# Performance work log

Measured on AMD Instinct MI355X. Metric: run time of the kernel, lower is better.

Reference implementation:

```python
import jax
import jax.numpy as jnp
from jax import lax
import numpy as np

D_MODEL = 1024
BATCH = 16
SEQ = 2048
DEPTH = 2

D_MIX = D_MODEL
N_GROUPS = 4
GROUP_WIDTH = D_MIX // N_GROUPS
A_HEADS = 4
A_DK = GROUP_WIDTH // A_HEADS
A_DV = GROUP_WIDTH // A_HEADS
A_CHUNK = 16
LB_FLOOR = 1e-30
B_HEADS = 4
B_Q_LORA = 256
B_KV_LORA = 128
B_NOPE = 64
B_ROPE = 32
B_V = GROUP_WIDTH // B_HEADS
ROPE_THETA = 10000.0
C_HEADS = 4
C_HEAD_DIM = GROUP_WIDTH // C_HEADS
FOX_GATE_BIAS = 3.0
D_GROUPS = 4
D_GROUP_DIM = GROUP_WIDTH // D_GROUPS
D_CHUNK = 128
Q_BLOCK = 128
D_FF = 2816
N_MOD = 9
ALPHA = (2 * DEPTH) ** 0.25
BETA = (8 * DEPTH) ** -0.25
LN_EPS = 1e-5
RMS_EPS = 1e-6
MIX_SPLIT_SIZES = (GROUP_WIDTH, GROUP_WIDTH, GROUP_WIDTH, GROUP_WIDTH,
                   B_Q_LORA, B_KV_LORA, B_ROPE,
                   GROUP_WIDTH, GROUP_WIDTH, GROUP_WIDTH, C_HEADS,
                   GROUP_WIDTH, GROUP_WIDTH)
MIX_IN_COLS = sum(MIX_SPLIT_SIZES)


def layer_norm(x, g, b):
    xf = x.astype(jnp.float32)
    mu = jnp.mean(xf, axis=-1, keepdims=True)
    var = jnp.mean(jnp.square(xf - mu), axis=-1, keepdims=True)
    return ((xf - mu) * lax.rsqrt(var + LN_EPS)).astype(x.dtype) * g + b


def rms_norm(x, g):
    xf = x.astype(jnp.float32)
    return (xf * lax.rsqrt(jnp.mean(xf * xf, axis=-1, keepdims=True) + RMS_EPS)).astype(x.dtype) * g


def swiglu_ffn(h, w_in, w_out):
    gate, up = jnp.split(h @ w_in, 2, axis=-1)
    return (jax.nn.silu(gate) * up) @ w_out


def rope(x, pos):
    half = x.shape[-1] // 2
    inv_freq = ROPE_THETA ** (-jnp.arange(half, dtype=jnp.float32) / half)
    ang = pos.astype(jnp.float32)[:, None] * inv_freq[None, :]
    cos = jnp.cos(ang)[None, :, None, :].astype(x.dtype)
    sin = jnp.sin(ang)[None, :, None, :].astype(x.dtype)
    x1, x2 = x[..., :half], x[..., half:]
    return jnp.concatenate([x1 * cos - x2 * sin, x1 * sin + x2 * cos], axis=-1)


def causal_softmax_attention(q, k, v, cum_log_f=None):
    b, s, h, dk = q.shape
    dv = v.shape[-1]
    n_blocks = s // Q_BLOCK
    scale = dk ** -0.5
    k_pos = jnp.arange(s)
    cum_t = None if cum_log_f is None else jnp.swapaxes(cum_log_f, 1, 2)

    def one_block(i):
        start = i * Q_BLOCK
        q_i = lax.dynamic_slice_in_dim(q, start, Q_BLOCK, axis=1)
        logits = jnp.einsum('bqhd,bkhd->bhqk', q_i, k,
                            preferred_element_type=jnp.float32) * scale
        if cum_t is not None:
            f_i = lax.dynamic_slice_in_dim(cum_t, start, Q_BLOCK, axis=2)
            logits = logits + (f_i[..., :, None] - cum_t[..., None, :])
        q_pos = start + jnp.arange(Q_BLOCK)
        logits = jnp.where(k_pos[None, :] <= q_pos[:, None], logits, -jnp.inf)
        p = jax.nn.softmax(logits, axis=-1).astype(v.dtype)
        return jnp.einsum('bhqk,bkhd->bqhd', p, v)

    out = lax.map(one_block, jnp.arange(n_blocks))
    return jnp.moveaxis(out, 0, 1).reshape(b, s, h * dv)


def hgrn2_mixer(q, f_logit, inp, g_out, lb, norm_g):
    b, s, _ = q.shape
    dt = q.dtype
    n_chunks = s // A_CHUNK
    lbf = lb.astype(jnp.float32)
    log_f = jnp.logaddexp(jnp.log(jnp.maximum(lbf, LB_FLOOR)),
                          jnp.log1p(-lbf) + jax.nn.log_sigmoid(f_logit.astype(jnp.float32)))
    k = -jnp.expm1(log_f)
    qf = jax.nn.silu(q.astype(jnp.float32))
    shp_k = (b, n_chunks, A_CHUNK, A_HEADS, A_DK)
    qf, k, log_f = qf.reshape(shp_k), k.reshape(shp_k), log_f.reshape(shp_k)
    v = inp.astype(jnp.float32).reshape(b, n_chunks, A_CHUNK, A_HEADS, A_DV)
    G = jnp.cumsum(log_f, axis=2)
    G_last = G[:, :, -1:]
    causal = jnp.tril(jnp.ones((A_CHUNK, A_CHUNK), dtype=bool))[None, None, :, :, None, None]
    rel = jnp.where(causal, G[:, :, :, None] - G[:, :, None, :], -jnp.inf)
    decay = jnp.exp(rel)
    scores = jnp.einsum('bctha,bcsha,bctsha->bchts', qf, k, decay)
    o_intra = jnp.einsum('bchts,bcshv->bcthv', scores, v)
    q_dec = qf * jnp.exp(G)
    k_to_end = k * jnp.exp(G_last - G)
    chunk_kv = jnp.einsum('bcsha,bcshv->cbhav', k_to_end, v)
    chunk_decay = jnp.transpose(jnp.exp(G_last[:, :, 0]), (1, 0, 2, 3))

    def step(state, xs):
        dec, kv = xs
        return dec[..., None] * state + kv, state

    state0 = jnp.zeros((b, A_HEADS, A_DK, A_DV), jnp.float32)
    _, state_in = lax.scan(step, state0, (chunk_decay, chunk_kv))
    o_inter = jnp.einsum('bctha,cbhav->bcthv', q_dec, state_in)
    o = (o_intra + o_inter).reshape(b, s, A_HEADS, A_DV)
    o = rms_norm(o, norm_g.astype(jnp.float32).reshape(A_HEADS, A_DV)).reshape(b, s, GROUP_WIDTH)
    return (o * jax.nn.silu(g_out.astype(jnp.float32))).astype(dt)


def mla_mixer(c_q, c_kv, k_rope, q_norm_g, kv_norm_g, w_uq, w_ukv, pos):
    b, s, _ = c_q.shape
    q = (rms_norm(c_q, q_norm_g) @ w_uq).reshape(b, s, B_HEADS, B_NOPE + B_ROPE)
    q_nope, q_rope = q[..., :B_NOPE], q[..., B_NOPE:]
    kv = (rms_norm(c_kv, kv_norm_g) @ w_ukv).reshape(b, s, B_HEADS, B_NOPE + B_V)
    k_nope, v = kv[..., :B_NOPE], kv[..., B_NOPE:]
    k_r = rope(k_rope[:, :, None, :], pos)
    q = jnp.concatenate([q_nope, rope(q_rope, pos)], axis=-1)
    k = jnp.concatenate([k_nope, jnp.broadcast_to(k_r, (b, s, B_HEADS, B_ROPE))], axis=-1)
    return causal_softmax_attention(q, k, v)


def fox_mixer(q, k, v, f_logit, b_f):
    b, s, _ = q.shape
    shp = (b, s, C_HEADS, C_HEAD_DIM)
    log_f = jax.nn.log_sigmoid(f_logit.astype(jnp.float32) + b_f.astype(jnp.float32))
    cum = jnp.cumsum(log_f, axis=1)
    return causal_softmax_attention(q.reshape(shp), k.reshape(shp), v.reshape(shp), cum)


def gmlp_mixer(u, v, ln_g, ln_b, w_s, b_s):
    b, s, _ = u.shape
    n_chunks = s // D_CHUNK
    u = jax.nn.gelu(u)
    v = layer_norm(jax.nn.gelu(v), ln_g, ln_b).reshape(b, n_chunks, D_CHUNK, D_GROUPS, D_GROUP_DIM)
    causal = jnp.tril(jnp.ones((D_CHUNK, D_CHUNK), dtype=bool))
    w = jnp.where(causal, w_s, 0.0)
    mixed = jnp.einsum('gts,bcsgd->bctgd', w, v) + jnp.swapaxes(b_s, 0, 1)[:, :, None]
    return u * mixed.reshape(b, s, GROUP_WIDTH)


def hybrid_token_mixer(h, w_in, w_out, lb, hgrn_norm_g, mla_q_norm_g, mla_kv_norm_g,
                       mla_w_uq, mla_w_ukv, fox_b_f, gmlp_ln_g, gmlp_ln_b, gmlp_w_s, gmlp_b_s):
    split_idx = [int(i) for i in np.cumsum(MIX_SPLIT_SIZES)[:-1]]
    proj = h @ w_in
    (a_q, a_f, a_i, a_g, b_cq, b_ckv, b_kr,
     c_q, c_k, c_v, c_f, d_u, d_v) = jnp.split(proj, split_idx, axis=-1)
    pos = jnp.arange(h.shape[1])
    o_a = hgrn2_mixer(a_q, a_f, a_i, a_g, lb, hgrn_norm_g)
    o_b = mla_mixer(b_cq, b_ckv, b_kr, mla_q_norm_g, mla_kv_norm_g, mla_w_uq, mla_w_ukv, pos)
    o_c = fox_mixer(c_q, c_k, c_v, c_f, fox_b_f)
    o_d = gmlp_mixer(d_u, d_v, gmlp_ln_g, gmlp_ln_b, gmlp_w_s, gmlp_b_s)
    return jnp.concatenate([o_a, o_b.astype(h.dtype), o_c.astype(h.dtype), o_d], axis=-1) @ w_out


def setup_inputs(seed: int = 0) -> dict:
    key = jax.random.key(seed)
    ks = jax.random.split(key, 23)
    L = DEPTH

    def nrm(k, shape, scale):
        return scale * jax.random.normal(k, shape, jnp.float32)

    return {
        'x': nrm(ks[0], (BATCH, SEQ, D_MODEL), 1.0),
        'c': nrm(ks[1], (BATCH, D_MODEL), 1.0),
        'ada_w': nrm(ks[2], (L, D_MODEL, N_MOD * D_MODEL), 0.1 * D_MODEL ** -0.5),
        'ada_b': nrm(ks[3], (L, N_MOD * D_MODEL), 0.01),
        'ln_g': 1.0 + nrm(ks[4], (L, 3, D_MODEL), 0.02),
        'ln_b': nrm(ks[5], (L, 3, D_MODEL), 0.02),
        'ffn1_w_in': nrm(ks[6], (L, D_MODEL, 2 * D_FF), D_MODEL ** -0.5),
        'ffn1_w_out': nrm(ks[7], (L, D_FF, D_MODEL), BETA * D_FF ** -0.5),
        'ffn2_w_in': nrm(ks[8], (L, D_MODEL, 2 * D_FF), D_MODEL ** -0.5),
        'ffn2_w_out': nrm(ks[9], (L, D_FF, D_MODEL), BETA * D_FF ** -0.5),
        'mix_w_in': nrm(ks[10], (L, D_MODEL, MIX_IN_COLS), D_MODEL ** -0.5),
        'mix_w_out': nrm(ks[11], (L, D_MIX, D_MODEL), BETA * D_MIX ** -0.5),
        'hgrn_lb_logits': nrm(ks[12], (L, GROUP_WIDTH), 0.5),
        'hgrn_norm_g': 1.0 + nrm(ks[13], (L, GROUP_WIDTH), 0.02),
        'mla_q_norm_g': 1.0 + nrm(ks[14], (L, B_Q_LORA), 0.02),
        'mla_kv_norm_g': 1.0 + nrm(ks[15], (L, B_KV_LORA), 0.02),
        'mla_w_uq': nrm(ks[16], (L, B_Q_LORA, B_HEADS * (B_NOPE + B_ROPE)), B_Q_LORA ** -0.5),
        'mla_w_ukv': nrm(ks[17], (L, B_KV_LORA, B_HEADS * (B_NOPE + B_V)), B_KV_LORA ** -0.5),
        'fox_b_f': FOX_GATE_BIAS + nrm(ks[18], (L, C_HEADS), 0.5),
        'gmlp_ln_g': 1.0 + nrm(ks[19], (L, GROUP_WIDTH), 0.02),
        'gmlp_ln_b': nrm(ks[20], (L, GROUP_WIDTH), 0.02),
        'gmlp_w_s': nrm(ks[21], (L, D_GROUPS, D_CHUNK, D_CHUNK), 0.5 * D_CHUNK ** -0.5),
        'gmlp_b_s': 1.0 + nrm(ks[22], (L, D_GROUPS, D_CHUNK), 0.02),
    }


def reference(x, c, ada_w, ada_b, ln_g, ln_b, ffn1_w_in, ffn1_w_out, ffn2_w_in, ffn2_w_out,
              mix_w_in, mix_w_out, hgrn_lb_logits, hgrn_norm_g, mla_q_norm_g, mla_kv_norm_g,
              mla_w_uq, mla_w_ukv, fox_b_f, gmlp_ln_g, gmlp_ln_b, gmlp_w_s, gmlp_b_s):
    lb_sm = jax.nn.softmax(hgrn_lb_logits.astype(jnp.float32), axis=0)
    lb_all = jnp.cumsum(lb_sm, axis=0) - lb_sm[0]
    c_act = jax.nn.silu(c)
    for l in range(DEPTH):
        mod = (c_act @ ada_w[l] + ada_b[l])[:, None, :]
        sh1, sc1, g1, sh2, sc2, g2, sh3, sc3, g3 = jnp.split(mod, N_MOD, axis=-1)
        h = x * (1.0 + sc1) + sh1
        x = layer_norm(ALPHA * x + 0.5 * (1.0 + g1) * swiglu_ffn(h, ffn1_w_in[l], ffn1_w_out[l]),
                       ln_g[l, 0], ln_b[l, 0])
        h = x * (1.0 + sc2) + sh2
        mixed = hybrid_token_mixer(h, mix_w_in[l], mix_w_out[l], lb_all[l], hgrn_norm_g[l],
                                   mla_q_norm_g[l], mla_kv_norm_g[l], mla_w_uq[l], mla_w_ukv[l],
                                   fox_b_f[l], gmlp_ln_g[l], gmlp_ln_b[l], gmlp_w_s[l], gmlp_b_s[l])
        x = layer_norm(ALPHA * x + (1.0 + g2) * mixed, ln_g[l, 1], ln_b[l, 1])
        h = x * (1.0 + sc3) + sh3
        x = layer_norm(ALPHA * x + 0.5 * (1.0 + g3) * swiglu_ffn(h, ffn2_w_in[l], ffn2_w_out[l]),
                       ln_g[l, 2], ln_b[l, 2])
    return x
```

## Files before the change

### kernel.hip

```cpp
#include <hip/hip_runtime.h>
#include <hip/hip_cooperative_groups.h>
#include <cstdio>
#include <cstdint>
#include <cmath>
__device__ __forceinline__ int tid_l() { int t = threadIdx.x; asm volatile("" : "+v"(t)); return t; }
__device__ __forceinline__ int bid_l() { int t = blockIdx.x; asm volatile("" : "+s"(t)); return t; }
__device__ __forceinline__ int opaque_i(int v) { asm volatile("" : "+s"(v)); return v; }
__device__ __forceinline__ int gdim_l() { int t = gridDim.x; asm volatile("" : "+s"(t)); return t; }
namespace pg8 {
#define PG8_LAS __attribute__((address_space(3)))
typedef unsigned short bf16_t;
typedef short bf16x8 __attribute__((ext_vector_type(8)));
typedef float f32x4 __attribute__((ext_vector_type(4)));
typedef unsigned u32x4 __attribute__((ext_vector_type(4)));
constexpr int BM = 256, BK = 64, HALF = 128, HTB = HALF * BK * 2  , STAGE_BYTES = 8 * HTB, NXCD = 8, WGM = 8;

__host__ __device__ __forceinline__ int lds_byte(int r, int c) { const int st = (r >> 4) * 2 + (c >> 5), rr = r & 15, cc = c & 31, ob = rr * 64 + cc * 2; return st * 1024 + (ob ^ (((ob >> 9) & 1) << 5)); }
__host__ __device__ __forceinline__ void stage_rc(int b, int& R, int& C) { const int st = b / 1024, sb = b % 1024, swz = sb ^ (((sb >> 9) & 1) << 5); R = (st >> 1) * 16 + swz / 64; C = (st & 1) * 32 + (swz % 64) / 2; }
__host__ __device__ __forceinline__ int perm32(int rho) { const int n = rho >> 4, i = rho & 15; return 8 * (i >> 2) + 4 * n + (i & 3); }

struct Unit { int pm, pn; };
struct Gemm { const bf16_t* A; const bf16_t* Bt; int M, N, K; };

struct StaticOrder {
// ... 190 lines not shown
            PG8_BAR; PG8_WAIT_L(0); PG8_MMA(1, 0, At, B0); PG8_BAR; PG8_SCHED;
            PG8_STAGE(PG8_SB(0, 1), b2 + hstep, voffB);
            PG8_WAIT_V(6); PG8_BAR; PG8_MMA(1, 1, At, B1); PG8_BAR;
            PG8_LDB(B0, 1, 0); PG8_SCHED; PG8_LDA(At, 1, 0); PG8_STAGE(PG8_SA(0, 1), a2 + hstep, voffA);
            PG8_WAIT_L(8); PG8_BAR; PG8_WAIT_L(0); PG8_MMA(0, 0, At, B0); PG8_BAR; PG8_SCHED;
            PG8_LDB(B1, 1, 1); PG8_STAGE(PG8_SB(1, 0), b3, voffB);
            PG8_BAR; PG8_WAIT_L(0); PG8_MMA(0, 1, At, B1); PG8_BAR;
            PG8_LDA(At, 1, 1); PG8_STAGE(PG8_SA(1, 0), a3, voffA);
            PG8_BAR; PG8_WAIT_L(0); PG8_MMA(1, 0, At, B0); PG8_BAR; PG8_SCHED;
            PG8_STAGE(PG8_SB(1, 1), b3 + hstep, voffB);
            PG8_WAIT_V(6); PG8_BAR; PG8_MMA(1, 1, At, B1); PG8_BAR;
            }
        }
        if constexpr (ALIGN_EPI) { if (wr == 0) PG8_BAR; }
        if constexpr (!Epi::AFTER_DRAIN) { E(acc, cur, wr, wc, fr, fq); S.done(cur); }
        if (!has_next) break;
#pragma unroll
        for (int a = 0; a < 2; ++a)
#pragma unroll
            for (int b = 0; b < 2; ++b)
#pragma unroll
                for (int m = 0; m < 4; ++m)
#pragma unroll
                    for (int n = 0; n < 2; ++n) acc[a][b][m][n] = (f32x4){0.f, 0.f, 0.f, 0.f};
        cur = nxt; cA = nA; cB = nB; ++ui;
        if constexpr (ALIGN_EPI) { if (wr == 1) PG8_BAR; }
    }
    PG8_WAIT_V(0);
    if constexpr (!ALIGN_EPI) { if (wr == 0) PG8_BAR; }
    PG8_BAR;
    if constexpr (Epi::AFTER_DRAIN) { E.fused(acc, cur, wr, wc, fr, fq, lds, wid, lane); S.done(cur); }
#undef PG8_SA
#undef PG8_SB
#undef PG8_STAGE
#undef PG8_LDA
#undef PG8_LDB
#undef PG8_MMA
#undef PG8_WAIT_V
#undef PG8_WAIT_L
#undef PG8_BAR
#undef PG8_SCHED
}
}

namespace cg = cooperative_groups;
#define LAS __attribute__((address_space(3)))
typedef unsigned short bf16;
typedef float f32x4 __attribute__((ext_vector_type(4)));
typedef float f32x16 __attribute__((ext_vector_type(16)));
typedef short bf16x8 __attribute__((ext_vector_type(8)));
typedef short s16x4 __attribute__((ext_vector_type(4)));
typedef unsigned u32x4 __attribute__((ext_vector_type(4)));
typedef unsigned u32x2 __attribute__((ext_vector_type(2)));

#ifndef MK_PER_PHASE
#define MK_PER_PHASE 0
#endif

constexpr int NB = 16, SEQ = 2048, DM = 1024, MROWS = NB * SEQ, DFF = 2816, NMIX = 2816  , NMOD = 9216;
constexpr float ALPHA_C = 1.4142135623730951f, LN_EPS_C = 1e-5f, RMS_EPS_C = 1e-6f, LOG2E = 1.4426950408889634f;
constexpr int PC_AQ = 0, PC_AF = 256, PC_AI = 512, PC_AG = 768, PC_BCQ = 1024, PC_BCKV = 1280, PC_BKR = 1408, PC_CQ = 1440, PC_CK = 1696, PC_CV = 1952, PC_DU = 2208, PC_DV = 2464, PC_CF = 2720;

constexpr size_t MiB = 1u << 20;
constexpr size_t WS_CTL = 0, WS_MOD = 1 * MiB, WS_ROPE = 3 * MiB, WS_FNEG = 3 * MiB + 512 * 1024;
constexpr size_t WS_WIN = 4 * MiB, WIN_SZ = 11 * MiB;
constexpr size_t WS_WOUT = 48 * MiB, WOUT_SZ = 5 * MiB + 512 * 1024;
constexpr size_t WS_WMIX = 70 * MiB, WMIX_SZ = 5 * MiB + 512 * 1024;
constexpr size_t WS_WMO = 81 * MiB, WMO_SZ = 2 * MiB;
constexpr size_t WS_WUQ = 85 * MiB, WUQ_SZ = 256 * 1024, WS_WUKV = 85 * MiB + 512 * 1024, WUKV_SZ = 128 * 1024;
constexpr size_t WS_H = 86 * MiB, WS_HID = 150 * MiB, WS_CAT = 326 * MiB, WS_QM = 390 * MiB, WS_KM = 414 * MiB, WS_VM = 438 * MiB, WS_CQN = 454 * MiB, WS_CKVN = 470 * MiB, WS_END = 478 * MiB;
constexpr int RING_BYTES = 131072, MISC_OFF = RING_BYTES + 320, LDS_BYTES = 147456;
constexpr int NPHASE = 28;

struct Args {
    const float* in[23]; float* out; unsigned char* ws; int ph_lo, ph_hi;
};
typedef const __attribute__((address_space(4))) Args* ArgsP;
__device__ __forceinline__ ArgsP launder(ArgsP p) { asm volatile("" : "+s"(p)); return p; }

__device__ __forceinline__ float wave_sum(float v) {
#pragma unroll
    for (int o = 1; o < 64; o <<= 1) v += __shfl_xor(v, o);
    return v;
}
__device__ __forceinline__ float bf2f(unsigned short b) { return __uint_as_float((unsigned)b << 16); }
__device__ __forceinline__ float bflo(unsigned u) { return __uint_as_float(u << 16); }
__device__ __forceinline__ float bfhi(unsigned u) { return __uint_as_float(u & 0xffff0000u); }
__device__ __forceinline__ unsigned pk_bf16(float lo, float hi) { return pg8::cvt_pk_bf16(lo, hi); }
__device__ __forceinline__ float silu_x(float x) { return x / (1.0f + __expf(-x)); }
__device__ __forceinline__ float gelu_tanh(float x) { const float y = 0.7978845608028654f * (x + 0.044715f * x * x * x); const float e = __expf(2.0f * y); const float th = 1.0f - 2.0f / (e + 1.0f); return 0.5f * x * (1.0f + th); }
#define LDS_FENCE() asm volatile("s_waitcnt lgkmcnt(0)" ::: "memory")

__device__ __forceinline__ void tr_item(const float* __restrict__ W, int K, int N, int k0, int ns, int nvalid, bf16* WT, int nd, LAS float* scr, int lane) {
    const int nn = lane & 31;
#pragma unroll 8
    for (int i = 0; i < 32; ++i) { const int kk = 2 * i + (lane >> 5); scr[kk * 33 + nn] = (nn < nvalid) ? W[(size_t)(k0 + kk) * N + ns + nn] : 0.f; }
    LDS_FENCE();
    const int c = lane & 7;
#pragma unroll
    for (int j = 0; j < 4; ++j) { const int n = (lane >> 3) + 8 * j; const LAS float* s = scr + (8 * c) * 33 + n;
        u32x4 o; o.x = pk_bf16(s[0 * 33], s[1 * 33]); o.y = pk_bf16(s[2 * 33], s[3 * 33]); o.z = pk_bf16(s[4 * 33], s[5 * 33]); o.w = pk_bf16(s[6 * 33], s[7 * 33]);
        *(u32x4*)(WT + (size_t)(nd + n) * K + k0 + 8 * c) = o; }
    LDS_FENCE();
}

__device__ __forceinline__ void p0_prologue(ArgsP ap, LAS unsigned char* lds) {
    const int tid = tid_l(), lane = tid & 63, wave = __builtin_amdgcn_readfirstlane(tid >> 6);
    unsigned char* ws = ap->ws;
    {
        LAS float* scr = (LAS float*)(lds + wave * 16384);
        const int gw = bid_l() * 8 + wave, NGW = gdim_l() * 8;
        constexpr int I_IN = 16 * 176, I_OUT = 44 * 32, I_MIX = 16 * 88, I_MO = 16 * 32, I_UQ = 4 * 16, I_UKV = 2 * 16;
        constexpr int PER_L = 2 * I_IN + 2 * I_OUT + I_MIX + I_MO + I_UQ + I_UKV;
        for (int it = gw; it < 2 * PER_L; it += NGW) {
            const int l = it / PER_L; int r = it % PER_L;
            if (r < 2 * I_IN) { const int f = r / I_IN; r %= I_IN; const int kb = r / 176, db = r % 176, pn = db >> 3, q = db & 7;
                const float* W = ap->in[f ? 8 : 6] + (size_t)l * 1024 * 5632; const int ns = (q < 4) ? (128 * pn + 32 * q) : (2816 + 128 * pn + 32 * (q - 4));
                tr_item(W, 1024, 5632, 64 * kb, ns, 32, (bf16*)(ws + WS_WIN + (size_t)(f * 2 + l) * WIN_SZ), 32 * db, scr, lane); continue; }
            r -= 2 * I_IN;
            if (r < 2 * I_OUT) { const int f = r / I_OUT; r %= I_OUT; const int kb = r / 32, db = r % 32;
                const float* W = ap->in[f ? 9 : 7] + (size_t)l * 2816 * 1024;
                tr_item(W, 2816, 1024, 64 * kb, 32 * db, 32, (bf16*)(ws + WS_WOUT + (size_t)(f * 2 + l) * WOUT_SZ), 32 * db, scr, lane); continue; }
            r -= 2 * I_OUT;
// ... 162 lines not shown
                const bf16x8 k0 = *(const LAS bf16x8*)kb, k1 = *(const LAS bf16x8*)(kb + 512);
                p0 = __builtin_amdgcn_mfma_f32_32x32x16_bf16(k0, qf[d0], p0, 0, 0, 0); p1 = __builtin_amdgcn_mfma_f32_32x32x16_bf16(k1, qf[d0], p1, 0, 0, 0); }
#pragma unroll
            for (int g = 0; g < 4; ++g) { f32x4 b0 = {0.f, 0.f, 0.f, 0.f}, b1 = {0.f, 0.f, 0.f, 0.f};
                if (BIAS) { b0 = *(const LAS f32x4*)(biasL + 8 * g + 4 * hi); b1 = *(const LAS f32x4*)(biasL + 32 + 8 * g + 4 * hi); }
#pragma unroll
                for (int i = 0; i < 4; ++i) { p0[4 * g + i] = p0[4 * g + i] * sc + b0[i]; p1[4 * g + i] = p1[4 * g + i] * sc + b1[i]; } }
            if (64 * t + 63 > q0) { const int qg = q0 + r32;
#pragma unroll
                for (int r = 0; r < 16; ++r) { const int kvg = 64 * t + crow(r, hi); if (kvg > qg) p0[r] = -INFINITY; if (kvg + 32 > qg) p1[r] = -INFINITY; } }
            float mt = fmaxf(p0[0], p1[0]);
#pragma unroll
            for (int r = 1; r < 16; ++r) mt = fmaxf(mt, fmaxf(p0[r], p1[r]));
            mt = fmaxf(mt, __shfl_xor(mt, 32));
            const float m_new = fmaxf(m_run, mt), alpha = __builtin_amdgcn_exp2f(m_run - m_new); m_run = m_new;
            float ls = 0.f;
#pragma unroll
            for (int r = 0; r < 16; ++r) { p0[r] = __builtin_amdgcn_exp2f(p0[r] - m_new); p1[r] = __builtin_amdgcn_exp2f(p1[r] - m_new); ls += p0[r] + p1[r]; }
            l_run = l_run * alpha + ls;
            if (hi == 0) wsf[r32] = alpha;
            LDS_FENCE();
#pragma unroll
            for (int g = 0; g < 4; ++g) { const f32x4 av = *(const LAS f32x4*)(wsf + 8 * g + 4 * hi);
#pragma unroll
                for (int i = 0; i < 4; ++i) { o0[4 * g + i] *= av[i]; o1[4 * g + i] *= av[i]; } }
            u32x4 pw[4];
#pragma unroll
            for (int k = 0; k < 2; ++k) {
                pw[k] = (u32x4){pk_bf16(p0[8 * k], p0[8 * k + 1]), pk_bf16(p0[8 * k + 2], p0[8 * k + 3]), pk_bf16(p0[8 * k + 4], p0[8 * k + 5]), pk_bf16(p0[8 * k + 6], p0[8 * k + 7])};
                pw[2 + k] = (u32x4){pk_bf16(p1[8 * k], p1[8 * k + 1]), pk_bf16(p1[8 * k + 2], p1[8 * k + 3]), pk_bf16(p1[8 * k + 4], p1[8 * k + 5]), pk_bf16(p1[8 * k + 6], p1[8 * k + 7])}; }
            const LAS unsigned char* vb = lds + AT_VOFF + ((lane >> 4) & 1) * 32 + (lane & 3) * 8 + (4 * hi + ((lane & 15) >> 2)) * 64;
#pragma unroll
            for (int ks = 0; ks < 4; ++ks) {
                const s16x4 l0 = vtr(vb + ks * 1024), h0 = vtr(vb + ks * 1024 + 512), l1 = vtr(vb + 4096 + ks * 1024), h1 = vtr(vb + 4096 + ks * 1024 + 512);
                const bf16x8 v0 = {l0[0], l0[1], l0[2], l0[3], h0[0], h0[1], h0[2], h0[3]}, v1 = {l1[0], l1[1], l1[2], l1[3], h1[0], h1[1], h1[2], h1[3]};
                const bf16x8 pa = __builtin_bit_cast(bf16x8, pw[ks]);
                o0 = __builtin_amdgcn_mfma_f32_32x32x16_bf16(pa, v0, o0, 0, 0, 0); o1 = __builtin_amdgcn_mfma_f32_32x32x16_bf16(pa, v1, o1, 0, 0, 0); }
            LDS_FENCE();
        }
    }
#undef AT_LOAD
    l_run += __shfl_xor(l_run, 32);
    if (hi == 0) wsf[32 + r32] = 1.0f / l_run;
    LDS_FENCE();
#pragma unroll
    for (int g = 0; g < 4; ++g) { const f32x4 rv = *(const LAS f32x4*)(wsf + 32 + 8 * g + 4 * hi);
#pragma unroll
        for (int i = 0; i < 4; ++i) { bf16* op = Op + (rowbase + q0 + 8 * g + 4 * hi + i) * 1024 + r32;
            op[0] = (bf16)(pk_bf16(o0[4 * g + i] * rv[i], 0.f) & 0xffffu); op[32] = (bf16)(pk_bf16(o1[4 * g + i] * rv[i], 0.f) & 0xffffu); } }
    LDS_FENCE();
    __syncthreads();
}

__device__ __forceinline__ void hgrn_unit(LAS unsigned char* lds, const bf16* PROJ, bf16* CAT, const float* lb_logits  , const float* norm_g  , int l, int b, int h) {
    LAS float* F = (LAS float*)lds;
    LAS float *QF = F, *KK = F + 1040, *GA = F + 2080, *LF = F + 3120, *QD = F + 4160, *KE = F + 5184, *DEC = F + 6208, *VV = F + 6272, *GO = F + 7296, *SC = F + 8320, *PI = F + 8592;
    const int tid = tid_l(), lane = tid & 63, w = __builtin_amdgcn_readfirstlane(tid >> 6);
    const int t1 = tid >> 5, a1 = 2 * (tid & 31);
    float la[2], l1p[2];
#pragma unroll
    for (int e = 0; e < 2; ++e) { float lbv = 0.f; if (l == 1) { const float z0 = lb_logits[64 * h + a1 + e], z1 = lb_logits[256 + 64 * h + a1 + e]; lbv = 1.0f / (1.0f + expf(z0 - z1)); }
        la[e] = logf(fmaxf(lbv, 1e-30f)); l1p[e] = log1pf(-lbv); }
    const float ng0 = norm_g[64 * h + a1], ng1 = norm_g[64 * h + a1 + 1];
    float st[8];
#pragma unroll
    for (int j = 0; j < 8; ++j) st[j] = 0.f;
    for (int c = 0; c < 128; ++c) {
        const size_t r0 = (size_t)b * SEQ + 16 * c;
        {
            const bf16* prow = PROJ + (r0 + t1) * NMIX + 64 * h + a1;
            const unsigned uq = *(const unsigned*)(prow + PC_AQ), uf = *(const unsigned*)(prow + PC_AF), ui = *(const unsigned*)(prow + PC_AI), ug = *(const unsigned*)(prow + PC_AG);
#pragma unroll
            for (int e = 0; e < 2; ++e) { const float q = e ? bfhi(uq) : bflo(uq), z = e ? bfhi(uf) : bflo(uf), iv = e ? bfhi(ui) : bflo(ui), gv = e ? bfhi(ug) : bflo(ug);
                const float lsig = fminf(z, 0.f) - log1pf(expf(-fabsf(z))); const float bb = l1p[e] + lsig; const float mx = fmaxf(la[e], bb);
                const float lf = mx + log1pf(expf(-fabsf(la[e] - bb)));
                QF[t1 * 65 + a1 + e] = silu_x(q); LF[t1 * 65 + a1 + e] = lf; KK[t1 * 65 + a1 + e] = -expm1f(lf); VV[t1 * 64 + a1 + e] = iv; GO[t1 * 64 + a1 + e] = gv; }
        }
        __syncthreads();
        {
#pragma unroll
            for (int e = 0; e < 2; ++e) { const int a = a1 + e; float pre = 0.f, tot = 0.f;
#pragma unroll
                for (int tt = 0; tt < 16; ++tt) { const float x = LF[tt * 65 + a]; tot += x; if (tt <= t1) pre += x; }
                GA[t1 * 65 + a] = pre; QD[t1 * 64 + a] = QF[t1 * 65 + a] * expf(pre); KE[t1 * 64 + a] = KK[t1 * 65 + a] * expf(tot - pre); if (t1 == 15) DEC[a] = expf(tot); }
        }
        __syncthreads();
        {
#pragma unroll
            for (int tt = 0; tt < 16; ++tt) { const f32x4 qa = *(const LAS f32x4*)(QD + tt * 64 + 8 * w), qb_ = *(const LAS f32x4*)(QD + tt * 64 + 8 * w + 4);
                PI[(w * 16 + tt) * 64 + lane] = (qa[0] * st[0] + qa[1] * st[1]) + (qa[2] * st[2] + qa[3] * st[3]) + (qb_[0] * st[4] + qb_[1] * st[5]) + (qb_[2] * st[6] + qb_[3] * st[7]); }
            { const f32x4 da = *(const LAS f32x4*)(DEC + 8 * w), db = *(const LAS f32x4*)(DEC + 8 * w + 4);
              st[0] *= da[0]; st[1] *= da[1]; st[2] *= da[2]; st[3] *= da[3]; st[4] *= db[0]; st[5] *= db[1]; st[6] *= db[2]; st[7] *= db[3]; }
#pragma unroll
            for (int s = 0; s < 16; ++s) { const float vv = VV[s * 64 + lane]; const f32x4 ka = *(const LAS f32x4*)(KE + s * 64 + 8 * w), kb = *(const LAS f32x4*)(KE + s * 64 + 8 * w + 4);
                st[0] += ka[0] * vv; st[1] += ka[1] * vv; st[2] += ka[2] * vv; st[3] += ka[3] * vv; st[4] += kb[0] * vv; st[5] += kb[1] * vv; st[6] += kb[2] * vv; st[7] += kb[3] * vv; }
            const int p = tid >> 1, half = tid & 1, tq = p >> 4, sk = p & 15; float val = 0.f;
            if (sk <= tq) {
#pragma unroll 8
                for (int a = 32 * half; a < 32 * half + 32; ++a) val += QF[tq * 65 + a] * KK[sk * 65 + a] * expf(GA[tq * 65 + a] - GA[sk * 65 + a]); }
            val += __shfl_xor(val, 1);
            if (half == 0) SC[tq * 17 + sk] = val;
        }
        __syncthreads();
        {
            float o[2];
#pragma unroll
            for (int e = 0; e < 2; ++e) { const int v = a1 + e; float s = 0.f;
#pragma unroll
                for (int ww = 0; ww < 8; ++ww) s += PI[(ww * 16 + t1) * 64 + v];
                for (int sk = 0; sk <= t1; ++sk) s += SC[t1 * 17 + sk] * VV[sk * 64 + v];
                o[e] = s; }
            float ss = o[0] * o[0] + o[1] * o[1];
#pragma unroll
            for (int of = 1; of < 32; of <<= 1) ss += __shfl_xor(ss, of);
            const float r = 1.f / sqrtf(ss * (1.f / 64) + RMS_EPS_C);
            const float y0 = o[0] * r * ng0 * silu_x(GO[t1 * 64 + a1]), y1 = o[1] * r * ng1 * silu_x(GO[t1 * 64 + a1 + 1]);
            *(unsigned*)(CAT + (r0 + t1) * 1024 + 64 * h + a1) = pk_bf16(y0, y1);
        }
        __syncthreads();
    }
}

__device__ __forceinline__ void gmlp_unit(LAS unsigned char* lds, const bf16* PROJ, bf16* CAT, const float* lng, const float* lnb, const float* __restrict__ ws_, const float* bs, int b, int ci) {
    LAS float* VT = (LAS float*)lds;
    const int tid = tid_l(), lane = tid & 63, w = __builtin_amdgcn_readfirstlane(tid >> 6);
    const size_t r0 = (size_t)b * SEQ + 128 * ci;
    { const f32x4 gv = ((const f32x4*)lng)[lane], bv = ((const f32x4*)lnb)[lane];
      for (int tt = 16 * w; tt < 16 * w + 16; ++tt) { const u32x2 u = *(const u32x2*)(PROJ + (r0 + tt) * NMIX + PC_DV + 4 * lane);
        f32x4 x = {gelu_tanh(bflo(u.x)), gelu_tanh(bfhi(u.x)), gelu_tanh(bflo(u.y)), gelu_tanh(bfhi(u.y))};
        const float mean = wave_sum((x[0] + x[1]) + (x[2] + x[3])) * (1.f / 256); x = x - mean;
        const float rstd = 1.f / sqrtf(wave_sum((x[0] * x[0] + x[1] * x[1]) + (x[2] * x[2] + x[3] * x[3])) * (1.f / 256) + LN_EPS_C);
        *(LAS f32x4*)(VT + tt * 256 + 4 * lane) = x * rstd * gv + bv; } }
    __syncthreads();
    { const int c = tid & 255, th = w >> 2, g = w & 3; const float* wg = ws_ + (size_t)g * 128 * 128;
      for (int j = 0; j < 8; ++j) { const int tb = th + 16 * j; float acc[8];
#pragma unroll
        for (int i = 0; i < 8; ++i) acc[i] = 0.f;
        for (int s = 0; s <= tb + 14; ++s) { const float v = VT[s * 256 + c];
#pragma unroll
            for (int i = 0; i < 8; ++i) { const int ti = tb + 2 * i; const float wv = (s <= ti) ? wg[ti * 128 + s] : 0.f; acc[i] += wv * v; } }
#pragma unroll
        for (int i = 0; i < 8; ++i) { const int ti = tb + 2 * i; const float mixed = acc[i] + bs[g * 128 + ti];
            const float u = gelu_tanh(bf2f(PROJ[(r0 + ti) * NMIX + PC_DU + c]));
            CAT[(r0 + ti) * 1024 + 768 + c] = (bf16)(pk_bf16(u * mixed, 0.f) & 0xffffu); } } }
    __syncthreads();
}

__device__ __forceinline__ void mixer_phase(ArgsP ap0, LAS unsigned char* lds, int l) {
    volatile LAS int* slot = (volatile LAS int*)(lds + MISC_OFF);
    constexpr int NU = 64 + 1024 + 256;
    for (;;) {
        ArgsP ap = launder(ap0);
        unsigned char* ws = ap->ws; const bf16* PROJ = (const bf16*)(ws + WS_HID); bf16* CAT = (bf16*)(ws + WS_CAT);
        __syncthreads();
        if (tid_l() == 0) *slot = (int)atomicAdd((unsigned*)(ws + WS_CTL) + 64 * (1 + l), 1u);
        __syncthreads();
        const int u = __builtin_amdgcn_readfirstlane(*slot);
        if (u >= NU) break;
        if (u < 64) { hgrn_unit(lds, PROJ, CAT, ap->in[12], ap->in[13] + l * 256, l, u >> 2, u & 3); }
        else if (u < 64 + 1024) { const int ai = u - 64, qb = 7 - (ai >> 7), rem = ai & 127, ty = rem & 1, bh = rem >> 1, b = bh >> 2, h = bh & 3;
            if (ty == 0) attn_unit<96, false, true>(lds, (const bf16*)(ws + WS_QM) + 96 * h, 384, (const bf16*)(ws + WS_KM) + 96 * h, 384, (const bf16*)(ws + WS_VM) + 64 * h, 256, nullptr, (const float*)(ws + WS_ROPE), 1.0f, CAT + 256 + 64 * h, b, qb);
            else attn_unit<64, true, false>(lds, PROJ + PC_CQ + 64 * h, NMIX, PROJ + PC_CK + 64 * h, NMIX, PROJ + PC_CV + 64 * h, NMIX, (const float*)(ws + WS_FNEG) + h, nullptr, 0.125f * LOG2E, CAT + 512 + 64 * h, b, qb); }
        else { const int gi = u - 64 - 1024; gmlp_unit(lds, PROJ, CAT, ap->in[19] + l * 256, ap->in[20] + l * 256, ap->in[21] + (size_t)l * 4 * 128 * 128, ap->in[22] + l * 512, gi >> 4, gi & 15); }
    }
}

__device__ __forceinline__ void run_phase(ArgsP ap0, LAS unsigned char* lds, int ph) {
    ArgsP ap = launder(ap0);
    unsigned char* ws = ap->ws; float* X = ap->out; float* mod = (float*)(ws + WS_MOD);
    bf16* H = (bf16*)(ws + WS_H); bf16* HID = (bf16*)(ws + WS_HID); bf16* CAT = (bf16*)(ws + WS_CAT);
    const int G = gdim_l(), bx = bid_l();
    if (ph == 0) { p0_prologue(ap, lds); return; }
    if (ph == 1) { ln_phase(ap->in[0], X, H, nullptr, nullptr, mod + 0 * 1024, mod + 1 * 1024, false); return; }
    const int l = (ph - 2) / 13, sp = (ph - 2) % 13; const float* modl = mod + (size_t)l * 16 * NMOD;
    if (sp == 0 || sp == 10) {
        const int f = sp == 10; pg8::Gemm g{H, (const bf16*)(ws + WS_WIN + (size_t)(f * 2 + l) * WIN_SZ), MROWS, 2 * DFF, DM}; pg8::StaticOrder S; S.init(MROWS, 2 * DFF, G, bx);
        pg8::EpiSwiGLU E{HID, DFF}; pg8::gemm_phase<pg8::EpiSwiGLU, pg8::StaticOrder, true, true>(lds, g, S, E);
    } else if (sp == 1 || sp == 11) {
        const int f = sp == 11; pg8::Gemm g{HID, (const bf16*)(ws + WS_WOUT + (size_t)(f * 2 + l) * WOUT_SZ), MROWS, DM, DFF}; pg8::StaticOrder S; S.init(MROWS, DM, G, bx);
        pg8::EpiResid E{X, modl + (f ? 8 : 2) * 1024, 0.5f, ALPHA_C}; pg8::gemm_phase<pg8::EpiResid, pg8::StaticOrder, true, true>(lds, g, S, E);
    } else if (sp == 2 || sp == 9 || sp == 12) {
        const int i = sp == 2 ? 0 : (sp == 9 ? 1 : 2); const float* g_ = ap->in[4] + (size_t)(l * 3 + i) * DM; const float* b_ = ap->in[5] + (size_t)(l * 3 + i) * DM;
        const bool last = (sp == 12 && l == 1); const float* mnext = (sp == 12) ? (mod + (size_t)(l + 1) * 16 * NMOD) : (modl + (size_t)(3 * (i + 1)) * 1024);
        ln_phase(nullptr, X, last ? nullptr : H, g_, b_, last ? nullptr : mnext, last ? nullptr : mnext + 1024, true);
    } else if (sp == 3) {
        pg8::Gemm g{H, (const bf16*)(ws + WS_WMIX + (size_t)l * WMIX_SZ), MROWS, NMIX, DM}; pg8::StaticOrder S; S.init(MROWS, NMIX, G, bx);
        pg8::EpiBf16<0> E{HID, NMIX, nullptr, 0, 0, 1.f}; pg8::gemm_phase<pg8::EpiBf16<0>, pg8::StaticOrder, true, true>(lds, g, S, E);
    } else if (sp == 4) {
        prep_phase(HID, (bf16*)(ws + WS_CQN), (bf16*)(ws + WS_CKVN), (bf16*)(ws + WS_KM), (float*)(ws + WS_FNEG), (const float*)(ws + WS_ROPE), ap->in[14] + l * 256, ap->in[15] + l * 128, ap->in[18] + l * 4);
    } else if (sp == 5) {
        { pg8::Gemm g{(const bf16*)(ws + WS_CQN), (const bf16*)(ws + WS_WUQ + (size_t)l * WUQ_SZ), MROWS, 512, opaque_i(256)}; pg8::StaticOrder S; S.init(MROWS, 512, G, bx);
          pg8::EpiQup E{(bf16*)(ws + WS_QM), 0.10206207261596575f * LOG2E}; pg8::gemm_phase<pg8::EpiQup, pg8::StaticOrder, true, true>(lds, g, S, E); }
    } else if (sp == 6) {
        { pg8::Gemm g{(const bf16*)(ws + WS_CKVN), (const bf16*)(ws + WS_WUKV + (size_t)l * WUKV_SZ), MROWS, 512, opaque_i(128)}; pg8::StaticOrder S; S.init(MROWS, 512, G, bx);
          pg8::EpiKVup E{(bf16*)(ws + WS_KM), (bf16*)(ws + WS_VM)}; pg8::gemm_phase<pg8::EpiKVup, pg8::StaticOrder, true, true>(lds, g, S, E); }
    } else if (sp == 7) {
        mixer_phase(ap0, lds, l);
    } else if (sp == 8) {
        pg8::Gemm g{CAT, (const bf16*)(ws + WS_WMO + (size_t)l * WMO_SZ), MROWS, DM, DM}; pg8::StaticOrder S; S.init(MROWS, DM, G, bx);
        pg8::EpiResid E{X, modl + 5 * 1024, 1.0f, ALPHA_C}; pg8::gemm_phase<pg8::EpiResid, pg8::StaticOrder, true, true>(lds, g, S, E);
    }
}
__global__ void __launch_bounds__(512, 2) fwd_kernel(Args A) {
    extern __shared__ __attribute__((aligned(16))) unsigned char lds_raw[];
    LAS unsigned char* lds = (LAS unsigned char*)lds_raw;
    cg::grid_group grid = cg::this_grid();
    ArgsP ap0 = (ArgsP)__builtin_amdgcn_kernarg_segment_ptr();
    const int lo = A.ph_lo, hi = A.ph_hi;
    for (int ph = lo; ph < hi; ++ph) {
        run_phase(ap0, lds, ph);
        if (ph + 1 < hi) grid.sync();
    }
}

extern "C" void kernel_launch(void* const* d_in, const int* in_sizes, int n_in, void* d_out, int out_size, void* d_ws, size_t ws_size, hipStream_t stream) {
    static int grid = 0;
    if (grid == 0) {
        if (n_in != 23 || out_size != MROWS * DM || ws_size < WS_END) { fprintf(stderr, "kernel_launch: unexpected shapes (n_in %d out %d ws %zu)\n", n_in, out_size, ws_size); grid = -1; return; }
        int dev = 0, cus = 0, per_cu = 0;
        hipGetDevice(&dev); hipDeviceGetAttribute(&cus, hipDeviceAttributeMultiprocessorCount, dev);
        if (hipFuncSetAttribute((const void*)fwd_kernel, hipFuncAttributeMaxDynamicSharedMemorySize, LDS_BYTES) != hipSuccess) { fprintf(stderr, "kernel_launch: hipFuncSetAttribute failed\n"); grid = -1; return; }
        hipOccupancyMaxActiveBlocksPerMultiprocessor(&per_cu, (const void*)fwd_kernel, 512, LDS_BYTES);
        (void)hipGetLastError();
        if (per_cu < 1) { fprintf(stderr, "kernel_launch: occupancy query says %d blocks per CU\n", per_cu); per_cu = 1; }
        grid = cus;
    }
    if (grid < 0) return;
    hipMemsetAsync((char*)d_ws + WS_CTL, 0, 4096, stream);
    Args a{};
    for (int i = 0; i < 23; ++i) a.in[i] = (const float*)d_in[i];
    a.out = (float*)d_out; a.ws = (unsigned char*)d_ws;
#if MK_PER_PHASE
    for (int ph = 0; ph < NPHASE; ++ph) { a.ph_lo = ph; a.ph_hi = ph + 1; hipLaunchKernelGGL(fwd_kernel, dim3(grid), dim3(512), LDS_BYTES, stream, a); }
#else
    a.ph_lo = 0; a.ph_hi = NPHASE;
    void* args[] = {&a};
    hipError_t e = hipLaunchCooperativeKernel((const void*)fwd_kernel, dim3(grid), dim3(512), args, LDS_BYTES, stream);
    if (e != hipSuccess) fprintf(stderr, "cooperative launch failed: %s (grid %d)\n", hipGetErrorString(e), grid);
#endif
}
```

Baseline: 6.745 ms.

## Split HGRN2 recurrence into chunked local pass, cross-chunk scan, and correction

The HGRN2 recurrence ran as 64 long sequential units, each walking all 128 chunks of a sequence, which serialised it inside the mixer phase. It is now split into three steps: a parallel local pass over 1024 sub-sequence units (each 128 tokens) that stores local outputs, decayed queries, end states and decays; a grid-wide scan that combines chunk states across the 16 sub-sequences; and a correction unit in the mixer that adds the carried-in state and applies RMSNorm and the output gate. The math is also switched to log2/exp2 with fast intrinsics, vectorised LDS accesses and padded strides. This adds fp32 workspace traffic and extra work in the prep and scan phases, and the fast intrinsics may slightly change numerics.

```diff
diff --git a/kernel.hip b/kernel.hip
--- a/kernel.hip
+++ b/kernel.hip
@@ -266,6 +266,7 @@
 typedef short s16x4 __attribute__((ext_vector_type(4)));
 typedef unsigned u32x4 __attribute__((ext_vector_type(4)));
 typedef unsigned u32x2 __attribute__((ext_vector_type(2)));
+typedef float f32x2 __attribute__((ext_vector_type(2)));
 
 #ifndef MK_PER_PHASE
 #define MK_PER_PHASE 0
@@ -282,7 +283,7 @@
 constexpr size_t WS_WMIX = 70 * MiB, WMIX_SZ = 5 * MiB + 512 * 1024;
 constexpr size_t WS_WMO = 81 * MiB, WMO_SZ = 2 * MiB;
 constexpr size_t WS_WUQ = 85 * MiB, WUQ_SZ = 256 * 1024, WS_WUKV = 85 * MiB + 512 * 1024, WUKV_SZ = 128 * 1024;
-constexpr size_t WS_H = 86 * MiB, WS_HID = 150 * MiB, WS_CAT = 326 * MiB, WS_QM = 390 * MiB, WS_KM = 414 * MiB, WS_VM = 438 * MiB, WS_CQN = 454 * MiB, WS_CKVN = 470 * MiB, WS_END = 478 * MiB;
+constexpr size_t WS_H = 86 * MiB, WS_HID = 150 * MiB, WS_CAT = 326 * MiB, WS_QM = 390 * MiB, WS_KM = 414 * MiB, WS_VM = 438 * MiB, WS_CQN = 454 * MiB, WS_CKVN = 470 * MiB, WS_END = 496 * MiB;
 constexpr int RING_BYTES = 131072, MISC_OFF = RING_BYTES + 320, LDS_BYTES = 147456;
 constexpr int NPHASE = 28;
 
@@ -551,52 +552,63 @@
     __syncthreads();
 }
 
-__device__ __forceinline__ void hgrn_unit(LAS unsigned char* lds, const bf16* PROJ, bf16* CAT, const float* lb_logits  , const float* norm_g  , int l, int b, int h) {
+constexpr size_t WS_OLOC = WS_H, WS_QDC = WS_H + 32 * MiB, WS_SST = 478 * MiB, WS_SDEC = 494 * MiB;
+constexpr int HP = 68;
+__device__ __forceinline__ void hgrnA_unit(LAS unsigned char* lds, const bf16* PROJ, float* OLOC, float* QDC, float* SST, float* SDEC, const float* lb_logits, int l, int b, int h, int sc) {
     LAS float* F = (LAS float*)lds;
-    LAS float *QF = F, *KK = F + 1040, *GA = F + 2080, *LF = F + 3120, *QD = F + 4160, *KE = F + 5184, *DEC = F + 6208, *VV = F + 6272, *GO = F + 7296, *SC = F + 8320, *PI = F + 8592;
+    LAS float *QF = F, *KK = F + 1088, *GA = F + 2176, *LF = F + 3264, *QD = F + 4352, *KE = F + 5376, *DEC = F + 6400, *VV = F + 6464, *SC = F + 7488, *PI = F + 7760;
     const int tid = tid_l(), lane = tid & 63, w = __builtin_amdgcn_readfirstlane(tid >> 6);
     const int t1 = tid >> 5, a1 = 2 * (tid & 31);
-    float la[2], l1p[2];
-#pragma unroll
-    for (int e = 0; e < 2; ++e) { float lbv = 0.f; if (l == 1) { const float z0 = lb_logits[64 * h + a1 + e], z1 = lb_logits[256 + 64 * h + a1 + e]; lbv = 1.0f / (1.0f + expf(z0 - z1)); }
-        la[e] = logf(fmaxf(lbv, 1e-30f)); l1p[e] = log1pf(-lbv); }
-    const float ng0 = norm_g[64 * h + a1], ng1 = norm_g[64 * h + a1 + 1];
+    float lbm[2], oml[2], gbase[2] = {0.f, 0.f};
+#pragma unroll
+    for (int e = 0; e < 2; ++e) { float lbv = 0.f; if (l == 1) { const float z0 = lb_logits[64 * h + a1 + e], z1 = lb_logits[256 + 64 * h + a1 + e]; lbv = 1.0f / (1.0f + __expf(z0 - z1)); }
+        lbm[e] = fmaxf(lbv, 1e-30f); oml[e] = 1.0f - lbv; }
     float st[8];
 #pragma unroll
     for (int j = 0; j < 8; ++j) st[j] = 0.f;
-    for (int c = 0; c < 128; ++c) {
-        const size_t r0 = (size_t)b * SEQ + 16 * c;
+    const size_t rs = (size_t)b * SEQ + 128 * sc;
+    for (int c = 0; c < 8; ++c) {
+        const size_t r0 = rs + 16 * c;
         {
             const bf16* prow = PROJ + (r0 + t1) * NMIX + 64 * h + a1;
-            const unsigned uq = *(const unsigned*)(prow + PC_AQ), uf = *(const unsigned*)(prow + PC_AF), ui = *(const unsigned*)(prow + PC_AI), ug = *(const unsigned*)(prow + PC_AG);
-#pragma unroll
-            for (int e = 0; e < 2; ++e) { const float q = e ? bfhi(uq) : bflo(uq), z = e ? bfhi(uf) : bflo(uf), iv = e ? bfhi(ui) : bflo(ui), gv = e ? bfhi(ug) : bflo(ug);
-                const float lsig = fminf(z, 0.f) - log1pf(expf(-fabsf(z))); const float bb = l1p[e] + lsig; const float mx = fmaxf(la[e], bb);
-                const float lf = mx + log1pf(expf(-fabsf(la[e] - bb)));
-                QF[t1 * 65 + a1 + e] = silu_x(q); LF[t1 * 65 + a1 + e] = lf; KK[t1 * 65 + a1 + e] = -expm1f(lf); VV[t1 * 64 + a1 + e] = iv; GO[t1 * 64 + a1 + e] = gv; }
+            const unsigned uq = *(const unsigned*)(prow + PC_AQ), uf = *(const unsigned*)(prow + PC_AF), ui = *(const unsigned*)(prow + PC_AI);
+            float qv[2], lv[2], kv[2];
+#pragma unroll
+            for (int e = 0; e < 2; ++e) { const float q = e ? bfhi(uq) : bflo(uq), z = e ? bfhi(uf) : bflo(uf);
+                const float ez = __expf(-fabsf(z)), rb = __builtin_amdgcn_rcpf(1.0f + ez), sbig = rb, ssm = ez * rb; const float sg = z >= 0.f ? sbig : ssm, nsg = z >= 0.f ? ssm : sbig;
+                qv[e] = silu_x(q); lv[e] = __log2f(lbm[e] + oml[e] * sg); kv[e] = oml[e] * nsg; }
+            *(LAS f32x2*)(QF + t1 * HP + a1) = (f32x2){qv[0], qv[1]}; *(LAS f32x2*)(LF + t1 * HP + a1) = (f32x2){lv[0], lv[1]}; *(LAS f32x2*)(KK + t1 * HP + a1) = (f32x2){kv[0], kv[1]};
+            *(LAS f32x2*)(VV + t1 * 64 + a1) = (f32x2){bflo(ui), bfhi(ui)};
         }
         __syncthreads();
         {
+            float qdc[2];
 #pragma unroll
             for (int e = 0; e < 2; ++e) { const int a = a1 + e; float pre = 0.f, tot = 0.f;
 #pragma unroll
-                for (int tt = 0; tt < 16; ++tt) { const float x = LF[tt * 65 + a]; tot += x; if (tt <= t1) pre += x; }
-                GA[t1 * 65 + a] = pre; QD[t1 * 64 + a] = QF[t1 * 65 + a] * expf(pre); KE[t1 * 64 + a] = KK[t1 * 65 + a] * expf(tot - pre); if (t1 == 15) DEC[a] = expf(tot); }
+                for (int tt = 0; tt < 16; ++tt) { const float x = LF[tt * HP + a]; tot += x; if (tt <= t1) pre += x; }
+                const float qf = QF[t1 * HP + a];
+                GA[t1 * HP + a] = pre; QD[t1 * 64 + a] = qf * __builtin_amdgcn_exp2f(pre); KE[t1 * 64 + a] = KK[t1 * HP + a] * __builtin_amdgcn_exp2f(tot - pre); if (t1 == 15) DEC[a] = __builtin_amdgcn_exp2f(tot);
+                qdc[e] = qf * __builtin_amdgcn_exp2f(pre + gbase[e]); gbase[e] += tot; }
+            *(f32x2*)(QDC + (r0 + t1) * 256 + 64 * h + a1) = (f32x2){qdc[0], qdc[1]};
         }
         __syncthreads();
         {
-#pragma unroll
+#pragma unroll 4
             for (int tt = 0; tt < 16; ++tt) { const f32x4 qa = *(const LAS f32x4*)(QD + tt * 64 + 8 * w), qb_ = *(const LAS f32x4*)(QD + tt * 64 + 8 * w + 4);
                 PI[(w * 16 + tt) * 64 + lane] = (qa[0] * st[0] + qa[1] * st[1]) + (qa[2] * st[2] + qa[3] * st[3]) + (qb_[0] * st[4] + qb_[1] * st[5]) + (qb_[2] * st[6] + qb_[3] * st[7]); }
             { const f32x4 da = *(const LAS f32x4*)(DEC + 8 * w), db = *(const LAS f32x4*)(DEC + 8 * w + 4);
               st[0] *= da[0]; st[1] *= da[1]; st[2] *= da[2]; st[3] *= da[3]; st[4] *= db[0]; st[5] *= db[1]; st[6] *= db[2]; st[7] *= db[3]; }
-#pragma unroll
+#pragma unroll 4
             for (int s = 0; s < 16; ++s) { const float vv = VV[s * 64 + lane]; const f32x4 ka = *(const LAS f32x4*)(KE + s * 64 + 8 * w), kb = *(const LAS f32x4*)(KE + s * 64 + 8 * w + 4);
                 st[0] += ka[0] * vv; st[1] += ka[1] * vv; st[2] += ka[2] * vv; st[3] += ka[3] * vv; st[4] += kb[0] * vv; st[5] += kb[1] * vv; st[6] += kb[2] * vv; st[7] += kb[3] * vv; }
             const int p = tid >> 1, half = tid & 1, tq = p >> 4, sk = p & 15; float val = 0.f;
             if (sk <= tq) {
-#pragma unroll 8
-                for (int a = 32 * half; a < 32 * half + 32; ++a) val += QF[tq * 65 + a] * KK[sk * 65 + a] * expf(GA[tq * 65 + a] - GA[sk * 65 + a]); }
+#pragma unroll
+                for (int a4 = 0; a4 < 8; ++a4) { const int a = 32 * half + 4 * a4;
+                    const f32x4 q4 = *(const LAS f32x4*)(QF + tq * HP + a), k4 = *(const LAS f32x4*)(KK + sk * HP + a), gt = *(const LAS f32x4*)(GA + tq * HP + a), gs = *(const LAS f32x4*)(GA + sk * HP + a);
+#pragma unroll
+                    for (int i = 0; i < 4; ++i) val += q4[i] * k4[i] * __builtin_amdgcn_exp2f(gt[i] - gs[i]); } }
             val += __shfl_xor(val, 1);
             if (half == 0) SC[tq * 17 + sk] = val;
         }
@@ -609,15 +621,44 @@
                 for (int ww = 0; ww < 8; ++ww) s += PI[(ww * 16 + t1) * 64 + v];
                 for (int sk = 0; sk <= t1; ++sk) s += SC[t1 * 17 + sk] * VV[sk * 64 + v];
                 o[e] = s; }
-            float ss = o[0] * o[0] + o[1] * o[1];
-#pragma unroll
-            for (int of = 1; of < 32; of <<= 1) ss += __shfl_xor(ss, of);
-            const float r = 1.f / sqrtf(ss * (1.f / 64) + RMS_EPS_C);
-            const float y0 = o[0] * r * ng0 * silu_x(GO[t1 * 64 + a1]), y1 = o[1] * r * ng1 * silu_x(GO[t1 * 64 + a1 + 1]);
-            *(unsigned*)(CAT + (r0 + t1) * 1024 + 64 * h + a1) = pk_bf16(y0, y1);
-        }
-        __syncthreads();
-    }
+            *(f32x2*)(OLOC + (r0 + t1) * 256 + 64 * h + a1) = (f32x2){o[0], o[1]};
+        }
+        __syncthreads();
+    }
+    const size_t u = ((size_t)(b * 4 + h) * 16 + sc);
+#pragma unroll
+    for (int j = 0; j < 8; ++j) SST[u * 4096 + (size_t)(8 * w + j) * 64 + lane] = st[j];
+    if (t1 == 0) { SDEC[u * 64 + a1] = __builtin_amdgcn_exp2f(gbase[0]); SDEC[u * 64 + a1 + 1] = __builtin_amdgcn_exp2f(gbase[1]); }
+}
+__device__ __forceinline__ void hgrn_scan(float* SST, const float* SDEC) {
+    const int g = bid_l() * 512 + tid_l(), NG = gdim_l() * 512;
+    for (int idx = g; idx < 64 * 4096; idx += NG) { const int bh = idx >> 12, e = idx & 4095, a = e >> 6;
+        float tv[16], dv[16];
+#pragma unroll
+        for (int sc = 0; sc < 16; ++sc) { tv[sc] = SST[((size_t)bh * 16 + sc) * 4096 + e]; dv[sc] = SDEC[((size_t)bh * 16 + sc) * 64 + a]; }
+        float run = 0.f;
+#pragma unroll
+        for (int sc = 0; sc < 16; ++sc) { SST[((size_t)bh * 16 + sc) * 4096 + e] = run; run = dv[sc] * run + tv[sc]; } }
+}
+__device__ __forceinline__ void hgrnC_unit(LAS unsigned char* lds, const bf16* PROJ, bf16* CAT, const float* OLOC, const float* QDC, const float* SST, const float* norm_g, int b, int h, int sc) {
+    LAS float* QL = (LAS float*)lds;
+    const int tid = tid_l(), lane = tid & 63, w = __builtin_amdgcn_readfirstlane(tid >> 6);
+    const size_t rs = (size_t)b * SEQ + 128 * sc;
+    for (int i = tid; i < 128 * 16; i += 512) { const int t = i >> 4, a4 = i & 15; *(LAS f32x4*)(QL + t * 64 + 4 * a4) = *(const f32x4*)(QDC + (rs + t) * 256 + 64 * h + 4 * a4); }
+    float sreg[64];
+    const float* sp = SST + ((size_t)(b * 4 + h) * 16 + sc) * 4096 + lane;
+#pragma unroll
+    for (int a = 0; a < 64; ++a) sreg[a] = sp[a * 64];
+    const float ng = norm_g[64 * h + lane];
+    __syncthreads();
+    for (int t = 16 * w; t < 16 * w + 16; ++t) { const size_t row = rs + t;
+        float o = OLOC[row * 256 + 64 * h + lane];
+#pragma unroll
+        for (int a4 = 0; a4 < 16; ++a4) { const f32x4 q = *(const LAS f32x4*)(QL + t * 64 + 4 * a4); o += (q[0] * sreg[4 * a4] + q[1] * sreg[4 * a4 + 1]) + (q[2] * sreg[4 * a4 + 2] + q[3] * sreg[4 * a4 + 3]); }
+        const float r = 1.f / sqrtf(wave_sum(o * o) * (1.f / 64) + RMS_EPS_C);
+        const float gv = bf2f(PROJ[row * NMIX + PC_AG + 64 * h + lane]);
+        CAT[row * 1024 + 64 * h + lane] = (bf16)(pk_bf16(o * r * ng * silu_x(gv), 0.f) & 0xffffu); }
+    __syncthreads();
 }
 
 __device__ __forceinline__ void gmlp_unit(LAS unsigned char* lds, const bf16* PROJ, bf16* CAT, const float* lng, const float* lnb, const float* __restrict__ ws_, const float* bs, int b, int ci) {
@@ -647,7 +688,7 @@
 
 __device__ __forceinline__ void mixer_phase(ArgsP ap0, LAS unsigned char* lds, int l) {
     volatile LAS int* slot = (volatile LAS int*)(lds + MISC_OFF);
-    constexpr int NU = 64 + 1024 + 256;
+    constexpr int NHC = 1024, NU = NHC + 1024 + 256;
     for (;;) {
         ArgsP ap = launder(ap0);
         unsigned char* ws = ap->ws; const bf16* PROJ = (const bf16*)(ws + WS_HID); bf16* CAT = (bf16*)(ws + WS_CAT);
@@ -656,11 +697,11 @@
         __syncthreads();
         const int u = __builtin_amdgcn_readfirstlane(*slot);
         if (u >= NU) break;
-        if (u < 64) { hgrn_unit(lds, PROJ, CAT, ap->in[12], ap->in[13] + l * 256, l, u >> 2, u & 3); }
-        else if (u < 64 + 1024) { const int ai = u - 64, qb = 7 - (ai >> 7), rem = ai & 127, ty = rem & 1, bh = rem >> 1, b = bh >> 2, h = bh & 3;
+        if (u < NHC) { hgrnC_unit(lds, PROJ, CAT, (const float*)(ws + WS_OLOC), (const float*)(ws + WS_QDC), (const float*)(ws + WS_SST), ap->in[13] + l * 256, u >> 6, (u >> 4) & 3, u & 15); }
+        else if (u < NHC + 1024) { const int ai = u - NHC, qb = 7 - (ai >> 7), rem = ai & 127, ty = rem & 1, bh = rem >> 1, b = bh >> 2, h = bh & 3;
             if (ty == 0) attn_unit<96, false, true>(lds, (const bf16*)(ws + WS_QM) + 96 * h, 384, (const bf16*)(ws + WS_KM) + 96 * h, 384, (const bf16*)(ws + WS_VM) + 64 * h, 256, nullptr, (const float*)(ws + WS_ROPE), 1.0f, CAT + 256 + 64 * h, b, qb);
             else attn_unit<64, true, false>(lds, PROJ + PC_CQ + 64 * h, NMIX, PROJ + PC_CK + 64 * h, NMIX, PROJ + PC_CV + 64 * h, NMIX, (const float*)(ws + WS_FNEG) + h, nullptr, 0.125f * LOG2E, CAT + 512 + 64 * h, b, qb); }
-        else { const int gi = u - 64 - 1024; gmlp_unit(lds, PROJ, CAT, ap->in[19] + l * 256, ap->in[20] + l * 256, ap->in[21] + (size_t)l * 4 * 128 * 128, ap->in[22] + l * 512, gi >> 4, gi & 15); }
+        else { const int gi = u - NHC - 1024; gmlp_unit(lds, PROJ, CAT, ap->in[19] + l * 256, ap->in[20] + l * 256, ap->in[21] + (size_t)l * 4 * 128 * 128, ap->in[22] + l * 512, gi >> 4, gi & 15); }
     }
 }
 
@@ -686,8 +727,10 @@
         pg8::Gemm g{H, (const bf16*)(ws + WS_WMIX + (size_t)l * WMIX_SZ), MROWS, NMIX, DM}; pg8::StaticOrder S; S.init(MROWS, NMIX, G, bx);
         pg8::EpiBf16<0> E{HID, NMIX, nullptr, 0, 0, 1.f}; pg8::gemm_phase<pg8::EpiBf16<0>, pg8::StaticOrder, true, true>(lds, g, S, E);
     } else if (sp == 4) {
+        for (int u = bx; u < 1024; u += G) hgrnA_unit(lds, HID, (float*)(ws + WS_OLOC), (float*)(ws + WS_QDC), (float*)(ws + WS_SST), (float*)(ws + WS_SDEC), ap->in[12], l, u >> 6, (u >> 4) & 3, u & 15);
         prep_phase(HID, (bf16*)(ws + WS_CQN), (bf16*)(ws + WS_CKVN), (bf16*)(ws + WS_KM), (float*)(ws + WS_FNEG), (const float*)(ws + WS_ROPE), ap->in[14] + l * 256, ap->in[15] + l * 128, ap->in[18] + l * 4);
     } else if (sp == 5) {
+        hgrn_scan((float*)(ws + WS_SST), (const float*)(ws + WS_SDEC));
         { pg8::Gemm g{(const bf16*)(ws + WS_CQN), (const bf16*)(ws + WS_WUQ + (size_t)l * WUQ_SZ), MROWS, 512, opaque_i(256)}; pg8::StaticOrder S; S.init(MROWS, 512, G, bx);
           pg8::EpiQup E{(bf16*)(ws + WS_QM), 0.10206207261596575f * LOG2E}; pg8::gemm_phase<pg8::EpiQup, pg8::StaticOrder, true, true>(lds, g, S, E); }
     } else if (sp == 6) {
```

Measured after the change: 5.518 ms. 18.2% less time.
